# Performance work log

Hardware: AMD Instinct MI355X
Metric: run time of the kernel (lower is better)

Reference implementation:

```python
"""Hybrid diffusion / flow-matching backbone: DEPTH layers over latent tokens with a context prefix.

Inputs:
  x     (BATCH, SEQ, D_MODEL)      noisy latent tokens (flattened GRID_W-wide latent grid)
  c     (BATCH, D_MODEL)           per-sample conditioning vector (timestep + pooled condition)
  ctx   (BATCH, CTX_LEN, D_MODEL)  context tokens (un-noised prefix, no grid / no position)
  c_ctx (D_MODEL,)                 learned constant conditioning for context tokens
  plus per-layer weights stacked along a leading DEPTH axis.
Output:
  (BATCH, SEQ, D_MODEL) latent stream after the final RMSNorm.

Per layer (same weights for context and latent tokens, adaLN-modulated by c or c_ctx):
  1. half-step SwiGLU FFN (macaron, residual weight 1/2)
  2. parallel token mixing from ONE combined input projection:
       A: 2-D neighbourhood attention (8x16 clamped window, learned 2-D relative bias,
          axial rotary on latent q/k, plus all context keys in the same softmax)
       B: chunked spatial-gating MLP (gMLP), 128-position chunks, 4 channel groups
     each branch projected to D_MODEL, merged by per-channel sigmoid gates, one output projection
  3. half-step SwiGLU FFN (macaron, residual weight 1/2)
Final RMSNorm.
"""
import jax, jax.numpy as jnp
from jax import lax

D_MODEL = 1024
BATCH = 2
SEQ = 16384
DEPTH = 2

GRID_W = 64
CTX_LEN = 256
NA_HEADS = 8
HEAD_DIM = 64
NA_WIDTH = NA_HEADS * HEAD_DIM
WIN_H = 8
WIN_W = 16
SG_GROUPS = 4
SG_CHUNK = 128
SG_WIDTH = 512
D_FF = 2816
ROPE_THETA = 10000.0
EPS = 1e-6
N_MOD = 9
Q0, K0, V0 = 0, NA_WIDTH, 2 * NA_WIDTH
U0 = 3 * NA_WIDTH
VS0 = U0 + SG_WIDTH
G0 = VS0 + SG_WIDTH
IN_COLS = G0 + 2 * D_MODEL


def rmsnorm(t, g):
    tf = t.astype(jnp.float32)
    y = tf * lax.rsqrt(jnp.mean(tf * tf, axis=-1, keepdims=True) + EPS)
    return (y * g.astype(jnp.float32)).astype(t.dtype)


def layernorm(t, g, b):
    tf = t.astype(jnp.float32)
    mu = jnp.mean(tf, axis=-1, keepdims=True)
    var = jnp.mean(jnp.square(tf - mu), axis=-1, keepdims=True)
    y = (tf - mu) * lax.rsqrt(var + EPS)
    return (y * g.astype(jnp.float32) + b.astype(jnp.float32)).astype(t.dtype)


def modulate(t, g, shift, scale):
    return rmsnorm(t, g) * (1.0 + scale) + shift


def ada_mod(cond, w, b):
    m = jax.nn.silu(cond) @ w + b
    return jnp.moveaxis(m.reshape(cond.shape[0], N_MOD, D_MODEL), 1, 0)[:, :, None, :]


def swiglu(h, w_up, w_down):
    a, b = jnp.split(h @ w_up, 2, axis=-1)
    return (jax.nn.silu(a) * b) @ w_down


def ffn_sublayer(t, mod, i, g, w_up, w_down):
    h = modulate(t, g, mod[3 * i], mod[3 * i + 1])
    return t + 0.5 * mod[3 * i + 2] * swiglu(h, w_up, w_down)


def heads(t):
    return t.reshape(*t.shape[:-1], NA_HEADS, HEAD_DIM)


def axial_rope(t, rows, cols):
    n_freq = HEAD_DIM // 4
    freqs = ROPE_THETA ** (-jnp.arange(n_freq, dtype=jnp.float32) / n_freq)
    ang = jnp.concatenate([rows[:, None] * freqs, cols[:, None] * freqs], axis=-1)
    cos = jnp.cos(ang)[None, :, None, :]
    sin = jnp.sin(ang)[None, :, None, :]
    tf = t.astype(jnp.float32).reshape(*t.shape[:-1], HEAD_DIM // 2, 2)
    e, o = tf[..., 0], tf[..., 1]
    out = jnp.stack([e * cos - o * sin, e * sin + o * cos], axis=-1).reshape(t.shape)
    return out.astype(t.dtype)


def neighbourhood_attention(q, k, v, k_ctx, v_ctx, rpb):
    """2-D neighbourhood attention over the latent grid plus all context keys.
    q, k, v: (B, N, H, hd) latent; k_ctx, v_ctx: (B, CTX, H, hd); rpb: (H, 2*WIN_H-1, 2*WIN_W-1).
    Returns (B, N, H*hd)."""
    B, N, H, hd = q.shape
    rows = N // GRID_W
    win_h = min(WIN_H, rows)
    n_nb = win_h * WIN_W
    scale = hd ** -0.5
    qg = q.reshape(B, rows, GRID_W, H, hd)
    kg = k.reshape(B, rows, GRID_W, H, hd)
    vg = v.reshape(B, rows, GRID_W, H, hd)
    cols = jnp.arange(GRID_W)
    col_start = jnp.clip(cols - WIN_W // 2, 0, GRID_W - WIN_W)
    col_idx = col_start[:, None] + jnp.arange(WIN_W)[None, :]
    dc = col_idx - cols[:, None] + (WIN_W - 1)
    rpb_c = rpb[:, :, dc]

    def row_block(r):
        rs = jnp.clip(r - WIN_H // 2, 0, rows - win_h)
        q_r = lax.dynamic_index_in_dim(qg, r, axis=1, keepdims=False)
        k_rows = lax.dynamic_slice_in_dim(kg, rs, win_h, axis=1)
        v_rows = lax.dynamic_slice_in_dim(vg, rs, win_h, axis=1)
        k_nb = jnp.moveaxis(k_rows[:, :, col_idx], 2, 1).reshape(B, GRID_W, n_nb, H, hd)
        v_nb = jnp.moveaxis(v_rows[:, :, col_idx], 2, 1).reshape(B, GRID_W, n_nb, H, hd)
        dr = rs + jnp.arange(win_h) - r + (WIN_H - 1)
        bias = jnp.moveaxis(jnp.take(rpb_c, dr, axis=1), 2, 1).reshape(H, GRID_W, n_nb)
        s_nb = jnp.einsum('bqhd,bqkhd->bhqk', q_r, k_nb).astype(jnp.float32) * scale \
            + bias.astype(jnp.float32)
        s_ctx = jnp.einsum('bqhd,bkhd->bhqk', q_r, k_ctx).astype(jnp.float32) * scale
        p = jax.nn.softmax(jnp.concatenate([s_nb, s_ctx], axis=-1), axis=-1).astype(v.dtype)
        return (jnp.einsum('bhqk,bqkhd->bqhd', p[..., :n_nb], v_nb)
                + jnp.einsum('bhqk,bkhd->bqhd', p[..., n_nb:], v_ctx))

    out = lax.map(row_block, jnp.arange(rows))
    return jnp.moveaxis(out, 0, 1).reshape(B, N, H * hd)


def context_attention(q, k, v):
    B, L, H, hd = q.shape
    s = jnp.einsum('bqhd,bkhd->bhqk', q, k).astype(jnp.float32) * (hd ** -0.5)
    p = jax.nn.softmax(s, axis=-1).astype(v.dtype)
    return jnp.einsum('bhqk,bkhd->bqhd', p, v).reshape(B, L, H * hd)


def chunk_spatial_gating(u, v, ln_g, ln_b, w_s, b_s):
    B, N, _ = v.shape
    vn = layernorm(v, ln_g, ln_b).reshape(B, N // SG_CHUNK, SG_CHUNK, SG_GROUPS, SG_WIDTH // SG_GROUPS)
    s = jnp.einsum('gpq,bnqgc->bnpgc', w_s, vn) + b_s.T[None, None, :, :, None]
    return u * s.reshape(B, N, SG_WIDTH)


def merge_branches(o_a, o_b, g_logits, b_gate, w_pa, w_pb, w_o):
    g_a, g_b = jnp.split(jax.nn.sigmoid(g_logits + b_gate), 2, axis=-1)
    return (g_a * (o_a @ w_pa) + g_b * (o_b @ w_pb)) @ w_o


def setup_inputs(seed: int = 0) -> dict:
    key = jax.random.key(seed)
    ks = jax.random.split(key, 24)
    f32 = jnp.float32
    nrm = lambda k, shape, s: jax.random.normal(k, shape, f32) * s
    D, L = D_MODEL, DEPTH
    return {
        "x": nrm(ks[0], (BATCH, SEQ, D), 1.0),
        "c": nrm(ks[1], (BATCH, D), 1.0),
        "ctx": nrm(ks[2], (BATCH, CTX_LEN, D), 1.0),
        "c_ctx": nrm(ks[3], (D,), 1.0),
        "w_ada": nrm(ks[4], (L, D, N_MOD * D), 0.5 * D ** -0.5),
        "b_ada": nrm(ks[5], (L, N_MOD * D), 0.02),
        "norm_g": 1.0 + nrm(ks[6], (L, 3, D), 0.02),
        "w_ff1_up": nrm(ks[7], (L, D, 2 * D_FF), D ** -0.5),
        "w_ff1_down": nrm(ks[8], (L, D_FF, D), D_FF ** -0.5),
        "w_in": nrm(ks[9], (L, D, IN_COLS), D ** -0.5),
        "b_gate": nrm(ks[10], (L, 2 * D), 0.02),
        "rpb": nrm(ks[11], (L, NA_HEADS, 2 * WIN_H - 1, 2 * WIN_W - 1), 0.1),
        "ln_v_g": 1.0 + nrm(ks[12], (L, SG_WIDTH), 0.02),
        "ln_v_b": nrm(ks[13], (L, SG_WIDTH), 0.02),
        "w_s": nrm(ks[14], (L, SG_GROUPS, SG_CHUNK, SG_CHUNK), 0.5 * SG_CHUNK ** -0.5),
        "b_s": 1.0 + nrm(ks[15], (L, SG_GROUPS, SG_CHUNK), 0.02),
        "w_pa": nrm(ks[16], (L, NA_WIDTH, D), NA_WIDTH ** -0.5),
        "w_pb": nrm(ks[17], (L, SG_WIDTH, D), SG_WIDTH ** -0.5),
        "w_o": nrm(ks[18], (L, D, D), D ** -0.5),
        "w_ff2_up": nrm(ks[19], (L, D, 2 * D_FF), D ** -0.5),
        "w_ff2_down": nrm(ks[20], (L, D_FF, D), D_FF ** -0.5),
        "final_g": 1.0 + nrm(ks[21], (D,), 0.02),
    }


def reference(x, c, ctx, c_ctx, w_ada, b_ada, norm_g, w_ff1_up, w_ff1_down, w_in, b_gate,
              rpb, ln_v_g, ln_v_b, w_s, b_s, w_pa, w_pb, w_o, w_ff2_up, w_ff2_down, final_g):
    N = x.shape[1]
    t = jnp.arange(N)
    pos_r = (t // GRID_W).astype(jnp.float32)
    pos_c = (t % GRID_W).astype(jnp.float32)
    gelu = jax.nn.gelu

    for l in range(DEPTH):
        last = l == DEPTH - 1
        mx = ada_mod(c, w_ada[l], b_ada[l])
        mc = ada_mod(c_ctx[None, :], w_ada[l], b_ada[l])

        x = ffn_sublayer(x, mx, 0, norm_g[l, 0], w_ff1_up[l], w_ff1_down[l])
        ctx = ffn_sublayer(ctx, mc, 0, norm_g[l, 0], w_ff1_up[l], w_ff1_down[l])

        hx = modulate(x, norm_g[l, 1], mx[3], mx[4])
        hc = modulate(ctx, norm_g[l, 1], mc[3], mc[4])
        px = hx @ w_in[l]
        if last:
            pc = hc @ w_in[l][:, K0:U0]
            kc, vc = heads(pc[..., :NA_WIDTH]), heads(pc[..., NA_WIDTH:])
        else:
            pc = hc @ w_in[l]
            kc, vc = heads(pc[..., K0:V0]), heads(pc[..., V0:U0])

        qx = axial_rope(heads(px[..., Q0:K0]), pos_r, pos_c)
        kx = axial_rope(heads(px[..., K0:V0]), pos_r, pos_c)
        o_a = neighbourhood_attention(qx, kx, heads(px[..., V0:U0]), kc, vc, rpb[l])
        o_b = chunk_spatial_gating(gelu(px[..., U0:VS0]), gelu(px[..., VS0:G0]),
                                   ln_v_g[l], ln_v_b[l], w_s[l], b_s[l])
        x = x + mx[5] * merge_branches(o_a, o_b, px[..., G0:], b_gate[l], w_pa[l], w_pb[l], w_o[l])

        if not last:
            o_ac = context_attention(heads(pc[..., Q0:K0]), kc, vc)
            o_bc = chunk_spatial_gating(gelu(pc[..., U0:VS0]), gelu(pc[..., VS0:G0]),
                                        ln_v_g[l], ln_v_b[l], w_s[l], b_s[l])
            ctx = ctx + mc[5] * merge_branches(o_ac, o_bc, pc[..., G0:], b_gate[l],
                                               w_pa[l], w_pb[l], w_o[l])
            ctx = ffn_sublayer(ctx, mc, 2, norm_g[l, 2], w_ff2_up[l], w_ff2_down[l])

        x = ffn_sublayer(x, mx, 2, norm_g[l, 2], w_ff2_up[l], w_ff2_down[l])

    return rmsnorm(x, final_g)
```

## Files before the change

kernel.hip:

```cpp
#include <hip/hip_runtime.h>
#include <hip/hip_cooperative_groups.h>
#include <cstdio>
#include <cstdint>
#include <cmath>
namespace pg8 {
#define PG8_LAS __attribute__((address_space(3)))
typedef unsigned short bf16_t;
typedef short bf16x8 __attribute__((ext_vector_type(8)));
typedef float f32x4 __attribute__((ext_vector_type(4)));
typedef unsigned u32x4 __attribute__((ext_vector_type(4)));
constexpr int BM = 256, BK = 64, HALF = 128, HTB = HALF * BK * 2  , STAGE_BYTES = 8 * HTB, NXCD = 8, WGM = 4;

__host__ __device__ __forceinline__ int lds_byte(int r, int c) { const int st = (r >> 4) * 2 + (c >> 5), rr = r & 15, cc = c & 31, ob = rr * 64 + cc * 2; return st * 1024 + (ob ^ (((ob >> 9) & 1) << 5)); }
__host__ __device__ __forceinline__ void stage_rc(int b, int& R, int& C) { const int st = b / 1024, sb = b % 1024, swz = sb ^ (((sb >> 9) & 1) << 5); R = (st >> 1) * 16 + swz / 64; C = (st & 1) * 32 + (swz % 64) / 2; }
__host__ __device__ __forceinline__ int perm32(int rho) { const int n = rho >> 4, i = rho & 15; return 8 * (i >> 2) + 4 * n + (i & 3); }

struct Unit { int pm, pn; };
struct Gemm { const bf16_t* A; const bf16_t* Bt; int M, N, K; };

struct StaticOrder {
    int nM, nN, nwg, G, c;
    __host__ __device__ void init(int M, int N, int G_, int c_) { nM = M / BM; nN = N / BM; nwg = nM * nN; G = G_; c = c_; }
    __host__ __device__ bool next(int i, Unit& u) const {
        const long L = (long)i * G + c; if (L >= nwg) return false;
        int wgid = (int)L; { const int q = nwg / NXCD, r = nwg % NXCD, xcd = wgid % NXCD, off = wgid / NXCD; wgid = (xcd < r ? xcd * (q + 1) : r * (q + 1) + (xcd - r) * q) + off; }
        const int nig = WGM * nN, gid = wgid / nig, fm = gid * WGM, gsz = (nM - fm) < WGM ? (nM - fm) : WGM;
        u.pm = fm + ((wgid % nig) % gsz); u.pn = (wgid % nig) / gsz; return true;
    }
    __device__ __forceinline__ void a_ready(const Unit&) const {}
    __device__ __forceinline__ void done(const Unit&) const {}
};

__device__ __forceinline__ unsigned cvt_pk_bf16(float lo, float hi) { unsigned r; asm volatile("v_cvt_pk_bf16_f32 %0, %1, %2" : "=v"(r) : "v"(lo), "v"(hi)); return r; }
constexpr int D_ = 1024, MX_ = 32768, MALL_ = 33280, DFF_ = 2816;
typedef float f32x2 __attribute__((ext_vector_type(2)));
__device__ __forceinline__ float fast_sigmoid(float x) { return __builtin_amdgcn_rcpf(1.0f + __builtin_amdgcn_exp2f(-1.4426950408889634f * x)); }
__device__ __forceinline__ float silu_f(float x) { return x * fast_sigmoid(x); }
__device__ __forceinline__ float gelu_tanh(float x) { const float u = 1.5957691216057308f * (x + 0.044715f * x * x * x); return x * fast_sigmoid(u); }
__device__ __forceinline__ float bf2f(unsigned short b) { return __uint_as_float(((unsigned)b) << 16); }
__device__ __forceinline__ float bflo(unsigned w) { return __uint_as_float(w << 16); }
__device__ __forceinline__ float bfhi(unsigned w) { return __uint_as_float(w & 0xffff0000u); }
__device__ __forceinline__ unsigned short f2bf_rne(float f) { unsigned u = __float_as_uint(f); return (unsigned short)((u + 0x7fffu + ((u >> 16) & 1u)) >> 16); }

__device__ __forceinline__ u32x4 quad_swap(unsigned lo0, unsigned lo1, unsigned hi0, unsigned hi1, int fq, int& coloff) {
    const bool odd = fq & 1;
    const unsigned s0 = odd ? lo0 : hi0, s1 = odd ? lo1 : hi1;
    const unsigned r0 = (unsigned)__shfl_xor((int)s0, 16), r1 = (unsigned)__shfl_xor((int)s1, 16);
    coloff = odd ? 16 + 4 * (fq - 1) : 4 * fq;
    u32x4 o; o.x = odd ? r0 : lo0; o.y = odd ? r1 : lo1; o.z = odd ? hi0 : r0; o.w = odd ? hi1 : r1; return o;
}

struct EpiSwiGLU {
    static constexpr bool PERM = true, AFTER_DRAIN = false;
    bf16_t* O;
    __device__ __forceinline__ void operator()(const f32x4 (&acc)[2][2][4][2], const Unit& u, int wr, int wc, int fr, int fq) const {
        const int row0 = u.pm * BM + wr * 64 + fr, col0 = u.pn * HALF + wc * 32 + 8 * fq;
#pragma unroll
        for (int ai = 0; ai < 2; ++ai)
#pragma unroll
            for (int m = 0; m < 4; ++m) {
                bf16_t* p = O + (size_t)(row0 + ai * HALF + m * 16) * DFF_ + col0;
                const f32x4 a0 = acc[ai][0][m][0], a1 = acc[ai][0][m][1], b0 = acc[ai][1][m][0], b1 = acc[ai][1][m][1];
                float h[8];
#pragma unroll
// ... 231 lines not shown
            PG8_WAIT_L(8); PG8_BAR; PG8_WAIT_L(0); PG8_MMA(0, 0, At, B0); PG8_BAR; PG8_SCHED;
            PG8_LDB(B1, 0, 1); PG8_STAGE(PG8_SB(0, 0), b2, voffB);
            PG8_BAR; PG8_WAIT_L(0); PG8_MMA(0, 1, At, B1); PG8_BAR;
            PG8_LDA(At, 0, 1); PG8_STAGE(PG8_SA(0, 0), a2, voffA);
            PG8_BAR; PG8_WAIT_L(0); PG8_MMA(1, 0, At, B0); PG8_BAR; PG8_SCHED;
            PG8_STAGE(PG8_SB(0, 1), b2 + hstep, voffB);
            PG8_WAIT_V(6); PG8_BAR; PG8_MMA(1, 1, At, B1); PG8_BAR;
            PG8_LDB(B0, 1, 0); PG8_SCHED; PG8_LDA(At, 1, 0); PG8_STAGE(PG8_SA(0, 1), a2 + hstep, voffA);
            PG8_WAIT_L(8); PG8_BAR; PG8_WAIT_L(0); PG8_MMA(0, 0, At, B0); PG8_BAR; PG8_SCHED;
            PG8_LDB(B1, 1, 1); PG8_STAGE(PG8_SB(1, 0), b3, voffB);
            PG8_BAR; PG8_WAIT_L(0); PG8_MMA(0, 1, At, B1); PG8_BAR;
            PG8_LDA(At, 1, 1); PG8_STAGE(PG8_SA(1, 0), a3, voffA);
            PG8_BAR; PG8_WAIT_L(0); PG8_MMA(1, 0, At, B0); PG8_BAR; PG8_SCHED;
            PG8_STAGE(PG8_SB(1, 1), b3 + hstep, voffB);
            PG8_WAIT_V(6); PG8_BAR; PG8_MMA(1, 1, At, B1); PG8_BAR;
            }
        }
        if constexpr (ALIGN_EPI) { if (wr == 0) PG8_BAR; }
        if constexpr (!Epi::AFTER_DRAIN) { E(acc, cur, wr, wc, fr, fq); S.done(cur); }
        if (!has_next) break;
#pragma unroll
        for (int a = 0; a < 2; ++a)
#pragma unroll
            for (int b = 0; b < 2; ++b)
#pragma unroll
                for (int m = 0; m < 4; ++m)
#pragma unroll
                    for (int n = 0; n < 2; ++n) acc[a][b][m][n] = (f32x4){0.f, 0.f, 0.f, 0.f};
        cur = nxt; cA = nA; cB = nB; ++ui;
        if constexpr (ALIGN_EPI) { if (wr == 1) PG8_BAR; }
    }
    PG8_WAIT_V(0);
    if constexpr (!ALIGN_EPI) { if (wr == 0) PG8_BAR; }
    PG8_BAR;
    if constexpr (Epi::AFTER_DRAIN) { E.fused(acc, cur, wr, wc, fr, fq, lds, wid, lane); S.done(cur); }
#undef PG8_SA
#undef PG8_SB
#undef PG8_STAGE
#undef PG8_LDA
#undef PG8_LDB
#undef PG8_MMA
#undef PG8_WAIT_V
#undef PG8_WAIT_L
#undef PG8_BAR
#undef PG8_SCHED
}
}

namespace cg = cooperative_groups;
using pg8::bf16_t; using pg8::bf16x8; using pg8::f32x4; using pg8::u32x4;
#define LAS __attribute__((address_space(3)))
typedef unsigned u32x2 __attribute__((ext_vector_type(2)));
constexpr int D = 1024, MX = 32768, MALL = 33280, DFF = 2816, INC = 4608;
constexpr int NWAVES = 8, NTHREADS = 512, LDS_BYTES = 147456 + 256;
constexpr float EPS = 1e-6f, LOG2E = 1.4426950408889634f, QSCALE = 0.125f * 1.4426950408889634f;

constexpr size_t MiB = 1u << 20;
constexpr size_t CTL_MOD = 0;
constexpr size_t CTL_STATS = 221184;
constexpr size_t CTL_ROPE = 753664;
constexpr size_t CTL_CNT = 794624;
constexpr size_t CTL_BAR = 802816;
constexpr size_t CTL_XBAR = 819200;
constexpr size_t CTL_BYTES = 1 * MiB;
constexpr int LDS_BARST = 147456;
static_assert(CTL_STATS == 2 * 3 * 9216 * 4 && CTL_ROPE == CTL_STATS + 2 * 33280 * 2 * 4 && CTL_CNT == CTL_ROPE + 320 * 128 && CTL_CNT + 8 * 256 <= CTL_BYTES, "ctl map");
constexpr size_t WS_W = 1 * MiB, W_LAYER = 49 * MiB;
constexpr size_t W_UP1 = 0, W_DN1 = 11 * MiB, W_IN = W_DN1 + 5 * MiB + MiB / 2, W_PAB = W_IN + 9 * MiB, W_O = W_PAB + 4 * MiB, W_UP2 = W_O + 2 * MiB, W_DN2 = W_UP2 + 11 * MiB, W_S = W_DN2 + 5 * MiB + MiB / 2;
static_assert(W_S + 131072 <= W_LAYER, "weights map");
constexpr size_t WS_XC = WS_W + 2 * W_LAYER;
constexpr size_t WS_H = WS_XC + 2 * MiB;
constexpr size_t WS_MIX = WS_H + 65 * MiB;
constexpr size_t WS_QU = WS_MIX;
constexpr size_t WS_KB = WS_QU + 65 * MiB;
constexpr size_t WS_VT = WS_KB + 32 * MiB + MiB / 2;
constexpr size_t WS_VST = WS_VT + 32 * MiB + MiB / 2;
constexpr size_t WS_GT = WS_VST + 32 * MiB + MiB / 2;
constexpr size_t WS_END = WS_GT + 130 * MiB;
constexpr size_t WS_MRG = WS_KB;
constexpr size_t WS_G = WS_MIX;
static_assert((size_t)MALL * DFF * 2 <= WS_END - WS_MIX && WS_END <= 512 * MiB, "ws map");

struct Args { const float* in[22]; float* out; unsigned char* ws; };
typedef const __attribute__((address_space(4))) unsigned long long* kptr_t;
#define GAS __attribute__((address_space(1)))
#define KPTR(T, i) ((T*)(GAS T*)kp[(i)])

__device__ __forceinline__ float wave_sum(float v) {
#pragma unroll
    for (int o = 1; o < 64; o <<= 1) v += __shfl_xor(v, o);
    return v;
}
typedef float f32x2_t __attribute__((ext_vector_type(2))); typedef __bf16 bf16x2_t __attribute__((ext_vector_type(2)));
__device__ __forceinline__ unsigned cvtpk_s(float lo, float hi) { f32x2_t v = {lo, hi}; bf16x2_t b = __builtin_convertvector(v, bf16x2_t); return __builtin_bit_cast(unsigned, b); }
#define LDS_WAIT() asm volatile("s_waitcnt lgkmcnt(0)" ::: "memory")

__device__ __forceinline__ void transpose_item(const float* W, int N, bf16_t* WT, int ldw, int drow0, int dk0, LAS float* scr, int k0, int n0, int lane) {
#pragma unroll 8
    for (int i = 0; i < 32; ++i) { const int kk = 2 * i + (lane >> 5); scr[kk * 33 + (lane & 31)] = W[(size_t)(k0 + kk) * N + n0 + (lane & 31)]; }
    LDS_WAIT(); asm volatile("" ::: "memory");
    const int c = lane & 7;
#pragma unroll
    for (int j = 0; j < 4; ++j) { const int n = (lane >> 3) + 8 * j; const LAS float* s = scr + (8 * c) * 33 + n;
        u32x4 o; o.x = cvtpk_s(s[0 * 33], s[1 * 33]); o.y = cvtpk_s(s[2 * 33], s[3 * 33]); o.z = cvtpk_s(s[4 * 33], s[5 * 33]); o.w = cvtpk_s(s[6 * 33], s[7 * 33]);
        *(u32x4*)(WT + (size_t)(drow0 + n) * ldw + dk0 + k0 + 8 * c) = o; }
    LDS_WAIT(); asm volatile("" ::: "memory");
}
__device__ __forceinline__ int up_row(int n0) { return n0 < DFF ? 256 * (n0 / 128) + (n0 % 128) : 256 * ((n0 - DFF) / 128) + 128 + ((n0 - DFF) % 128); }

constexpr int IT_UP = 16 * 176, IT_DN = 44 * 32, IT_IN = 16 * 144, IT_P = 8 * 32, IT_O = 16 * 32, IT_Z = 2048, IT_S = 128;
constexpr int IT_LAYER = 2 * IT_UP + 2 * IT_DN + IT_IN + 2 * IT_P + IT_O + IT_Z + IT_S;
constexpr int IT_ADA = 2 * 36 * 16, IT_XC = 2048, IT_ROPE = 80;
constexpr int IT_TOTAL = IT_ADA + 2 * IT_LAYER + IT_XC + IT_ROPE;

__device__ __forceinline__ void prologue(const kptr_t kp, LAS float* scr, int gw, int NGW, int lane) {
    unsigned char* ws = KPTR(unsigned char, 23);
    for (int it = gw; it < IT_TOTAL; it += NGW) {
        int r = it;
// ... 28 lines not shown
            if (r < IT_UP) { const int kb = r / 176, nb = r % 176; transpose_item(KPTR(const float, 19) + (size_t)l * D * 2 * DFF, 2 * DFF, (bf16_t*)(wl + W_UP2), D, up_row(32 * nb), 0, scr, 64 * kb, 32 * nb, lane); continue; } r -= IT_UP;
            if (r < IT_DN) { const int kb = r / 32, nb = r % 32; transpose_item(KPTR(const float, 20) + (size_t)l * DFF * D, D, (bf16_t*)(wl + W_DN2), DFF, 32 * nb, 0, scr, 64 * kb, 32 * nb, lane); continue; } r -= IT_DN;
            if (r < IT_Z) {
                const int zk0 = ((r & 255) < 128) ? 512 : 0;
                *(u32x4*)((bf16_t*)(wl + W_PAB) + (size_t)r * D + zk0 + 8 * lane) = (u32x4){0u, 0u, 0u, 0u}; continue; } r -= IT_Z;
            {
                const float* s = KPTR(const float, 14) + (size_t)l * 65536 + (size_t)(r * 64 + lane) * 8; const f32x4 v0 = *(const f32x4*)s, v1 = *(const f32x4*)(s + 4);
                u32x4 o; o.x = cvtpk_s(v0[0], v0[1]); o.y = cvtpk_s(v0[2], v0[3]); o.z = cvtpk_s(v1[0], v1[1]); o.w = cvtpk_s(v1[2], v1[3]);
                *(u32x4*)((bf16_t*)(wl + W_S) + (size_t)(r * 64 + lane) * 8) = o; continue; }
        }
        r -= 2 * IT_LAYER;
        if (r < IT_XC) { const size_t idx = (size_t)(r * 64 + lane) * 4; *(f32x4*)((float*)(ws + WS_XC) + idx) = *(const f32x4*)(KPTR(const float, 2) + idx); continue; }
        r -= IT_XC;
        {
            const int id = r * 64 + lane, pos = id >> 4, j = id & 15; const int p = pos < 256 ? pos : pos - 256;
            const float freq = powf(10000.0f, -(float)j / 16.0f); const float ang = (float)p * freq;
            float* t = (float*)(ws + CTL_ROPE) + (size_t)id * 2; t[0] = cosf(ang); t[1] = sinf(ang);
        }
    }
}

__device__ __forceinline__ void modpass(const float* xs_main, const float* xs_ctx, const float* mod_l, const float* g, int i, bf16_t* H, int nrows, int gw, int NGW, int lane) {
    for (int row = gw; row < nrows; row += NGW) {
        const float* xr = row < MX ? xs_main + (size_t)row * D : xs_ctx + (size_t)(row - MX) * D;
        const int cond = row < 16384 ? 0 : (row < MX ? 1 : 2);
        const float* shift = mod_l + cond * 9216 + 3 * i * 1024; const float* scale = shift + 1024;
        f32x4 v[4]; float ss = 0.f;
#pragma unroll
        for (int j = 0; j < 4; ++j) { v[j] = *(const f32x4*)(xr + 4 * lane + 256 * j); ss += (v[j][0] * v[j][0] + v[j][1] * v[j][1]) + (v[j][2] * v[j][2] + v[j][3] * v[j][3]); }
        const float rstd = 1.0f / sqrtf(wave_sum(ss) * (1.0f / D) + EPS);
#pragma unroll
        for (int j = 0; j < 4; ++j) {
            const int c = 4 * lane + 256 * j; const f32x4 gg = *(const f32x4*)(g + c), sc = *(const f32x4*)(scale + c), sh = *(const f32x4*)(shift + c);
            const f32x4 o = v[j] * rstd * gg * (sc + 1.0f) + sh;
            u32x2 w; w.x = cvtpk_s(o[0], o[1]); w.y = cvtpk_s(o[2], o[3]);
            *(u32x2*)(H + (size_t)row * D + c) = w;
        }
    }
}
__device__ __forceinline__ void final_norm(float* out, const float* g, int gw, int NGW, int lane) {
    for (int row = gw; row < MX; row += NGW) {
        float* xr = out + (size_t)row * D; f32x4 v[4]; float ss = 0.f;
#pragma unroll
        for (int j = 0; j < 4; ++j) { v[j] = *(const f32x4*)(xr + 4 * lane + 256 * j); ss += (v[j][0] * v[j][0] + v[j][1] * v[j][1]) + (v[j][2] * v[j][2] + v[j][3] * v[j][3]); }
        const float rstd = 1.0f / sqrtf(wave_sum(ss) * (1.0f / D) + EPS);
#pragma unroll
        for (int j = 0; j < 4; ++j) { const int c = 4 * lane + 256 * j; *(f32x4*)(xr + c) = v[j] * rstd * *(const f32x4*)(g + c); }
    }
}

#define MFMA16(a, b, c) __builtin_amdgcn_mfma_f32_16x16x32_bf16((a), (b), (c), 0, 0, 0)
__device__ __forceinline__ int wq_next(unsigned* cnt, int lane) { unsigned v = 0u; if (lane == 0) v = atomicAdd(cnt, 1u); return (int)__builtin_amdgcn_readfirstlane(v); }

__device__ __forceinline__ void attn_unit(int u, const bf16_t* KB, const bf16_t* VT, const bf16_t* QU, bf16_t* OB, const LAS float* rpb_l, LAS unsigned char* ot, int lane_) {
    int lane = lane_; asm volatile("" : "+v"(lane));
    const int fr = lane & 15, fq = lane >> 4;
    const bool isx = u < 16384;
    int b, h, cb, r = 0, qrow0, rs = 0, c0 = 0;
    if (isx) { cb = u & 3; h = (u >> 2) & 7; r = (u >> 5) & 255; b = u >> 13; qrow0 = b * 16384 + r * 64 + 16 * cb; rs = min(max(r - 4, 0), 248); c0 = (cb == 0) ? 0 : (cb == 1 ? 8 : (cb == 2 ? 24 : 32)); }
    else { const int uu = u - 16384; cb = uu & 3; h = (uu >> 2) & 7; const int rg = (uu >> 5) & 3; b = uu >> 7; qrow0 = MX + b * 256 + rg * 64 + 16 * cb; }
    bf16x8 bq0, bq1; { const bf16_t* qp = QU + (size_t)(qrow0 + fr) * 1024 + h * 64 + 8 * fq; bq0 = *(const bf16x8*)qp; bq1 = *(const bf16x8*)(qp + 32); }
    const int kk0 = 8 * (fr >> 2) + (fr & 3);
    const f32x4 z4 = {0.f, 0.f, 0.f, 0.f};
    const float NEG = -INFINITY;
    f32x4 st[8][2];
    f32x4 o[4] = {z4, z4, z4, z4};
    float m = NEG, l = 0.f;
    bf16x8 fb[32];
#define ATTN_SB() __builtin_amdgcn_sched_barrier(0)
    if (isx) {
        const bf16_t* kp0 = KB + ((size_t)h * MALL + (b * 16384 + rs * 64 + c0 + kk0)) * 64 + 8 * fq;
#pragma unroll
        for (int i = 0; i < 8; ++i)
#pragma unroll
            for (int t = 0; t < 2; ++t) { const bf16_t* kp = kp0 + (size_t)(i * 64 + 4 * t) * 64; fb[i * 4 + t * 2] = *(const bf16x8*)kp; fb[i * 4 + t * 2 + 1] = *(const bf16x8*)(kp + 32); }
        ATTN_SB();
#pragma unroll
        for (int i = 0; i < 8; ++i)
#pragma unroll
            for (int t = 0; t < 2; ++t) { f32x4 s = MFMA16(fb[i * 4 + t * 2], bq0, z4); s = MFMA16(fb[i * 4 + t * 2 + 1], bq1, s); st[i][t] = s; }
        ATTN_SB();
        const bf16_t* vp0 = VT + ((size_t)(((b * 16384 + rs * 64 + c0) >> 3) + fq) * 512 + h * 64 + fr) * 8;
#pragma unroll
        for (int i = 0; i < 8; ++i)
#pragma unroll
            for (int dt = 0; dt < 4; ++dt) fb[i * 4 + dt] = *(const bf16x8*)(vp0 + (size_t)(i * 8 * 512 + dt * 16) * 8);
        ATTN_SB();
        const int c = 16 * cb + fr, cs = min(max(c - 8, 0), 48); const LAS float* rp = rpb_l + h * 465 + (rs - r + 7) * 31;
#pragma unroll
        for (int t = 0; t < 2; ++t)
#pragma unroll
            for (int e = 0; e < 4; ++e) { const int kc = c0 + 8 * fq + 4 * t + e; const bool valid = (kc >= cs) && (kc < cs + 16); const int dc = min(max(kc - c + 15, 0), 30);
                float bz[8];
#pragma unroll
                for (int i = 0; i < 8; ++i) bz[i] = rp[i * 31 + dc];
                asm volatile("" : "+v"(bz[0]), "+v"(bz[1]), "+v"(bz[2]), "+v"(bz[3]), "+v"(bz[4]), "+v"(bz[5]), "+v"(bz[6]), "+v"(bz[7]));
#pragma unroll
                for (int i = 0; i < 8; ++i) st[i][t][e] = valid ? st[i][t][e] + bz[i] : NEG; }
#pragma unroll
        for (int g = 0; g < 8; ++g)
#pragma unroll
            for (int t = 0; t < 2; ++t) m = fmaxf(m, fmaxf(fmaxf(st[g][t][0], st[g][t][1]), fmaxf(st[g][t][2], st[g][t][3])));
        m = fmaxf(m, __shfl_xor(m, 16)); m = fmaxf(m, __shfl_xor(m, 32));
#pragma unroll
        for (int g = 0; g < 8; ++g)
#pragma unroll
            for (int t = 0; t < 2; ++t)
#pragma unroll
                for (int e = 0; e < 4; ++e) { const float p = __builtin_amdgcn_exp2f(st[g][t][e] - m); st[g][t][e] = p; l += p; }
        ATTN_SB();
#pragma unroll
        for (int i = 0; i < 8; ++i) {
            u32x4 pw; pw.x = cvtpk_s(st[i][0][0], st[i][0][1]); pw.y = cvtpk_s(st[i][0][2], st[i][0][3]); pw.z = cvtpk_s(st[i][1][0], st[i][1][1]); pw.w = cvtpk_s(st[i][1][2], st[i][1][3]);
            const bf16x8 pa = __builtin_bit_cast(bf16x8, pw);
#pragma unroll
            for (int dt = 0; dt < 4; ++dt) o[dt] = MFMA16(pa, fb[i * 4 + dt], o[dt]);
        }
        ATTN_SB();
    }
    {
        const bf16_t* kp0 = KB + ((size_t)h * MALL + (MX + b * 256 + kk0)) * 64 + 8 * fq;
#pragma unroll
        for (int j = 0; j < 8; ++j)
#pragma unroll
            for (int t = 0; t < 2; ++t) { const bf16_t* kp = kp0 + (size_t)(32 * j + 4 * t) * 64; fb[j * 4 + t * 2] = *(const bf16x8*)kp; fb[j * 4 + t * 2 + 1] = *(const bf16x8*)(kp + 32); }
        ATTN_SB();
#pragma unroll
        for (int j = 0; j < 8; ++j)
#pragma unroll
            for (int t = 0; t < 2; ++t) { f32x4 s = MFMA16(fb[j * 4 + t * 2], bq0, z4); s = MFMA16(fb[j * 4 + t * 2 + 1], bq1, s); st[j][t] = s; }
        ATTN_SB();
        const bf16_t* vp0 = VT + ((size_t)(((MX + b * 256) >> 3) + fq) * 512 + h * 64 + fr) * 8;
#pragma unroll
        for (int j = 0; j < 8; ++j)
#pragma unroll
            for (int dt = 0; dt < 4; ++dt) fb[j * 4 + dt] = *(const bf16x8*)(vp0 + (size_t)(j * 4 * 512 + dt * 16) * 8);
        ATTN_SB();
        float m2 = NEG;
#pragma unroll
        for (int g = 0; g < 8; ++g)
#pragma unroll
            for (int t = 0; t < 2; ++t) m2 = fmaxf(m2, fmaxf(fmaxf(st[g][t][0], st[g][t][1]), fmaxf(st[g][t][2], st[g][t][3])));
        m2 = fmaxf(m2, __shfl_xor(m2, 16)); m2 = fmaxf(m2, __shfl_xor(m2, 32));
        const float mn = fmaxf(m, m2);
        const float alpha = __builtin_amdgcn_exp2f(m - mn);
        l *= alpha;
#pragma unroll
        for (int e = 0; e < 4; ++e) { const float aq = __shfl(alpha, 4 * fq + e);
#pragma unroll
            for (int dt = 0; dt < 4; ++dt) o[dt][e] *= aq; }
#pragma unroll
        for (int g = 0; g < 8; ++g)
#pragma unroll
            for (int t = 0; t < 2; ++t)
#pragma unroll
                for (int e = 0; e < 4; ++e) { const float p = __builtin_amdgcn_exp2f(st[g][t][e] - mn); st[g][t][e] = p; l += p; }
        ATTN_SB();
#pragma unroll
        for (int j = 0; j < 8; ++j) {
            u32x4 pw; pw.x = cvtpk_s(st[j][0][0], st[j][0][1]); pw.y = cvtpk_s(st[j][0][2], st[j][0][3]); pw.z = cvtpk_s(st[j][1][0], st[j][1][1]); pw.w = cvtpk_s(st[j][1][2], st[j][1][3]);
            const bf16x8 pa = __builtin_bit_cast(bf16x8, pw);
#pragma unroll
            for (int dt = 0; dt < 4; ++dt) o[dt] = MFMA16(pa, fb[j * 4 + dt], o[dt]);
        }
    }
    __builtin_amdgcn_sched_barrier(0);
    l += __shfl_xor(l, 16); l += __shfl_xor(l, 32);
    const float inv = 1.0f / l;
    asm volatile("" ::: "memory");
#pragma unroll
    for (int e = 0; e < 4; ++e) { const float il = __shfl(inv, 4 * fq + e);
#pragma unroll
        for (int dt = 0; dt < 4; ++dt) *(LAS unsigned short*)(ot + (4 * fq + e) * 128 + (dt * 16 + fr) * 2) = pg8::f2bf_rne(o[dt][e] * il); }
    asm volatile("" ::: "memory");
#pragma unroll
    for (int k = 0; k < 2; ++k) { const int p = lane + 64 * k, q = p >> 3, dc = p & 7;
        const u32x4 w = *(const LAS u32x4*)(ot + q * 128 + dc * 16);
        *(u32x4*)(OB + (size_t)(qrow0 + q) * 1024 + h * 64 + dc * 8) = w; }
    asm volatile("" ::: "memory");
}

template <int NMT> __device__ __forceinline__ void sg_unit(int chunk, int g, int cofs, const bf16_t* VST, const bf16_t* QU, bf16_t* OB, const float* stats, const float* lng, const float* lnb, const bf16_t* WSb, const float* bs, int lane_) {
    int lane = lane_; asm volatile("" : "+v"(lane));
    const int fr = lane & 15, fq = lane >> 4;
    const int R0 = chunk < 256 ? chunk * 128 : MX + (chunk - 256) * 128;
    const int ch0 = g * 128 + cofs;
    u32x4 raw[NMT][4]; pg8::f32x2 sv[4][8];
#pragma unroll
    for (int ks = 0; ks < 4; ++ks) {
// ... 165 lines not shown


__device__ __forceinline__ void gbar(int k, int word = 0) {
    asm volatile("s_waitcnt vmcnt(0)" ::: "memory");
    __syncthreads();
    if (threadIdx.x == 0) {
        const kptr_t kp = kargs(); unsigned* cnt = (unsigned*)(KPTR(unsigned char, 23) + CTL_BAR) + word;
        __builtin_amdgcn_fence(__ATOMIC_RELEASE, "agent");
        asm volatile("s_waitcnt vmcnt(0)" ::: "memory");
        (void)__hip_atomic_fetch_add(cnt, 1u, __ATOMIC_RELAXED, __HIP_MEMORY_SCOPE_AGENT);
        const unsigned target = (unsigned)(k + 1) * gridDim.x;
        unsigned sp = 0u;
        while (__hip_atomic_load(cnt, __ATOMIC_RELAXED, __HIP_MEMORY_SCOPE_AGENT) < target) { __builtin_amdgcn_s_sleep(1); if (++sp > (1u << 24)) break; }
        __builtin_amdgcn_fence(__ATOMIC_ACQUIRE, "agent");
        asm volatile("s_waitcnt vmcnt(0)" ::: "memory");
    }
    __syncthreads();
}
#ifdef PROBE_SYNC
#define GSYNC(j) do { gbar(2 * (L * 11 + (j))); gbar(2 * (L * 11 + (j)) + 1); } while (0)
#else
__device__ __forceinline__ void xbar(LAS unsigned char* lds) {
    const kptr_t kp = kargs(); XcdBarrier b; b.bar = (unsigned*)(KPTR(unsigned char, 23) + CTL_XBAR); b.x = xb_xcc_id(); b.st = (volatile LAS unsigned*)(lds + LDS_BARST);
    xcd_barrier(b);
}
#define GSYNC(j) xbar(lds)
#endif
template <int L> __device__ __forceinline__ void layer_fwd(cg::grid_group& grid, LAS unsigned char* lds) {
    constexpr int Mr = (L == 0) ? MALL : MX;
    constexpr size_t WL = WS_W + (size_t)L * W_LAYER, MODL = CTL_MOD + (size_t)L * 3 * 9216 * 4, STL = CTL_STATS + (size_t)L * MALL * 2 * 4;
    { PH_BEGIN(); modpass(L == 0 ? KIN(0) : KOUT(), (const float*)(ws + WS_XC), (const float*)(ws + MODL), KIN(6) + (size_t)(L * 3 + 0) * D, 0, (bf16_t*)(ws + WS_H), MALL, gw, NGW, lane); }
    GSYNC(0);
    { PH_BEGIN(); run_gemm(lds, (const bf16_t*)(ws + WS_H), (const bf16_t*)(ws + WL + W_UP1), MALL, 2 * DFF, D, pg8::EpiSwiGLU{(bf16_t*)(ws + WS_G)}); }
    GSYNC(1);
    { PH_BEGIN(); run_gemm(lds, (const bf16_t*)(ws + WS_G), (const bf16_t*)(ws + WL + W_DN1), MX, D, DFF,
                           pg8::EpiResid{L == 0 ? KIN(0) : KOUT(), (const float*)(ws + WS_XC), KOUT(), (float*)(ws + WS_XC), (const float*)(ws + MODL) + 2 * 1024, 0.5f}); }
    { PH_BEGIN(); ctx_resid_gemm((const bf16_t*)(ws + WS_G), (const bf16_t*)(ws + WL + W_DN1), DFF, (float*)(ws + WS_XC), (const float*)(ws + MODL) + 2 * 9216 + 2 * 1024, 0.5f, gw, NGW, lane); }
    GSYNC(2);
    { PH_BEGIN(); modpass(KOUT(), (const float*)(ws + WS_XC), (const float*)(ws + MODL), KIN(6) + (size_t)(L * 3 + 1) * D, 1, (bf16_t*)(ws + WS_H), MALL, gw, NGW, lane); }
    GSYNC(3);
    { PH_BEGIN(); run_gemm(lds, (const bf16_t*)(ws + WS_H), (const bf16_t*)(ws + WL + W_IN), MALL, INC, D,
                           pg8::EpiWin{(bf16_t*)(ws + WS_QU), (bf16_t*)(ws + WS_KB), (bf16_t*)(ws + WS_VT), (bf16_t*)(ws + WS_VST), (bf16_t*)(ws + WS_GT), KIN(10) + (size_t)L * 2048,
                                       (const f32x4*)(ws + CTL_ROPE), (const f32x4*)(ws + CTL_ROPE) + 256 * 8, (float*)(ws + STL), QSCALE, lds + 131072}); }
    GSYNC(4);
#ifdef PROBE_ATTN
    constexpr int NREP_ATTN = 2;
#else
    constexpr int NREP_ATTN = 1;
#endif
#pragma unroll 1
    for (int rep = 0; rep < NREP_ATTN; ++rep) { PH_BEGIN();
        if (rep > 0) gbar(L, 64);
        unsigned* cnt_attn = (unsigned*)(ws + CTL_CNT) + 64 * (2 * L) + 256 * rep;
        constexpr int nat = (L == 0) ? 16384 + 256 : 16384;
        { const float* rg = KIN(11) + (size_t)L * 8 * 465; for (int i = threadIdx.x; i < 8 * 465; i += NTHREADS) ((LAS float*)lds)[i] = rg[i] * LOG2E; }
        __syncthreads();
        const bool stat = gridDim.x == 256; const int lw = (blockIdx.x >> 3) * 8 + wave, qbase = stat ? 16384 : 0;
#pragma unroll 1
        for (int it = 0; ; ++it) {
            int u;
            if (stat && it < 8) { const int pair = it * 8 + (lw >> 5), bb = pair >> 5, rr = 32 * (blockIdx.x & 7) + (pair & 31); u = (bb << 13) | (rr << 5) | (lw & 31); }
            else { u = qbase + wq_next(cnt_attn, lane); if (u >= nat) break; }
            attn_unit(u, (const bf16_t*)(ws + WS_KB), (const bf16_t*)(ws + WS_VT), (const bf16_t*)(ws + WS_QU), (bf16_t*)(ws + WS_H), (const LAS float*)lds, lds + 16384 + wave * 2048, lane);
        }
    }
    { PH_BEGIN();
        unsigned* cnt_sg = (unsigned*)(ws + CTL_CNT) + 64 * (2 * L + 1);
        const bf16_t* VSTp = (const bf16_t*)(ws + WS_VST); const bf16_t* QUp = (const bf16_t*)(ws + WS_QU); bf16_t* OBp = (bf16_t*)(ws + WS_H); const float* stp = (const float*)(ws + STL); const bf16_t* wsb = (const bf16_t*)(ws + WL + W_S);
        for (int u = gw; u < 2048; u += NGW) sg_unit<4>(u >> 3, (u >> 1) & 3, (u & 1) * 64, VSTp, QUp, OBp, stp, KIN(12) + L * 512, KIN(13) + L * 512, wsb, KIN(15) + L * 512, lane);
        if (L == 0)
            for (;;) { const int u = wq_next(cnt_sg, lane); if (u >= 64) break; sg_unit<2>(256 + (u >> 4), (u >> 2) & 3, (u & 3) * 32, VSTp, QUp, OBp, stp, KIN(12) + L * 512, KIN(13) + L * 512, wsb, KIN(15) + L * 512, lane); }
    }
    GSYNC(5);
    { PH_BEGIN(); run_gemm(lds, (const bf16_t*)(ws + WS_H), (const bf16_t*)(ws + WL + W_PAB), Mr, 2048, D, pg8::EpiMerge{(const bf16_t*)(ws + WS_GT), (bf16_t*)(ws + WS_MRG)}); }
    GSYNC(6);
    { PH_BEGIN(); run_gemm(lds, (const bf16_t*)(ws + WS_MRG), (const bf16_t*)(ws + WL + W_O), MX, D, D,
                           pg8::EpiResid{KOUT(), (const float*)(ws + WS_XC), KOUT(), (float*)(ws + WS_XC), (const float*)(ws + MODL) + 5 * 1024, 1.0f}); }
    if (L == 0) { PH_BEGIN(); ctx_resid_gemm((const bf16_t*)(ws + WS_MRG), (const bf16_t*)(ws + WL + W_O), D, (float*)(ws + WS_XC), (const float*)(ws + MODL) + 2 * 9216 + 5 * 1024, 1.0f, gw, NGW, lane); }
    GSYNC(7);
    { PH_BEGIN(); modpass(KOUT(), (const float*)(ws + WS_XC), (const float*)(ws + MODL), KIN(6) + (size_t)(L * 3 + 2) * D, 2, (bf16_t*)(ws + WS_H), Mr, gw, NGW, lane); }
    GSYNC(8);
    { PH_BEGIN(); run_gemm(lds, (const bf16_t*)(ws + WS_H), (const bf16_t*)(ws + WL + W_UP2), Mr, 2 * DFF, D, pg8::EpiSwiGLU{(bf16_t*)(ws + WS_G)}); }
    GSYNC(9);
    { PH_BEGIN(); run_gemm(lds, (const bf16_t*)(ws + WS_G), (const bf16_t*)(ws + WL + W_DN2), MX, D, DFF,
                           pg8::EpiResid{KOUT(), (const float*)(ws + WS_XC), KOUT(), (float*)(ws + WS_XC), (const float*)(ws + MODL) + 8 * 1024, 0.5f}); }
    if (L == 0) { PH_BEGIN(); ctx_resid_gemm((const bf16_t*)(ws + WS_G), (const bf16_t*)(ws + WL + W_DN2), DFF, (float*)(ws + WS_XC), (const float*)(ws + MODL) + 2 * 9216 + 8 * 1024, 0.5f, gw, NGW, lane); }
    GSYNC(10);
}

__global__ void __launch_bounds__(NTHREADS, 2) mega_fwd(Args a) {
    extern __shared__ __attribute__((aligned(16))) unsigned char lds_raw[];
    cg::grid_group grid = cg::this_grid();
    LAS unsigned char* lds = (LAS unsigned char*)lds_raw;
    if (threadIdx.x < 2) ((volatile LAS unsigned*)(lds + LDS_BARST))[threadIdx.x] = 0u;
    __syncthreads();
    { const kptr_t kp = kargs(); (void)xcd_barrier_post((unsigned*)(KPTR(unsigned char, 23) + CTL_XBAR), (volatile LAS unsigned*)(lds + LDS_BARST)); }
    { PH_BEGIN(); prologue(kp, (LAS float*)(lds + wave * 16384), gw, NGW, lane); }
    if (gridDim.y == 0x7fffffffu) grid.sync();
    xbar(lds);
    layer_fwd<0>(grid, lds);
    layer_fwd<1>(grid, lds);
    { PH_BEGIN(); final_norm(KOUT(), KIN(21), gw, NGW, lane); }
}

extern "C" void kernel_launch(void* const* d_in, const int* in_sizes, int n_in, void* d_out, int out_size, void* d_ws, size_t ws_size, hipStream_t stream) {
    static int grid = 0;
    if (grid == 0) {
        if (n_in != 22 || out_size != MX * D || ws_size < WS_END) { fprintf(stderr, "kernel_launch: unexpected problem (n_in %d, out %d, ws %zu)\n", n_in, out_size, ws_size); grid = -1; return; }
        int dev = 0, cus = 0, per_cu = 0;
        hipGetDevice(&dev); hipDeviceGetAttribute(&cus, hipDeviceAttributeMultiprocessorCount, dev);
        if (hipFuncSetAttribute((const void*)mega_fwd, hipFuncAttributeMaxDynamicSharedMemorySize, LDS_BYTES) != hipSuccess) { fprintf(stderr, "kernel_launch: hipFuncSetAttribute failed\n"); grid = -1; return; }
        if (hipOccupancyMaxActiveBlocksPerMultiprocessor(&per_cu, (const void*)mega_fwd, NTHREADS, LDS_BYTES) != hipSuccess || per_cu < 1) { fprintf(stderr, "kernel_launch: occupancy query gave %d\n", per_cu); per_cu = 1; }
        (void)hipGetLastError();
        grid = cus * per_cu;
        fprintf(stderr, "kernel_launch: grid %d (cus %d x %d)\n", grid, cus, per_cu);
    }
    if (grid < 0) return;
    hipMemsetAsync((char*)d_ws, 0, CTL_BYTES, stream);
    Args a{};
    for (int i = 0; i < 22; ++i) a.in[i] = (const float*)d_in[i];
    a.out = (float*)d_out; a.ws = (unsigned char*)d_ws;
    void* args[] = {&a};
    hipError_t e = hipLaunchCooperativeKernel((const void*)mega_fwd, dim3(grid), dim3(NTHREADS), args, LDS_BYTES, stream);
    if (e != hipSuccess) fprintf(stderr, "cooperative launch failed: %s (grid %d)\n", hipGetErrorString(e), grid);
}
```

Before: 4.109 ms.

## Stage context K/V in LDS and statically schedule neighbourhood-attention units

Context keys and values for two heads per batch are loaded cooperatively into swizzled LDS, and each attention unit reads its context fragments from LDS instead of global memory. The dynamic atomic work queue is replaced by a fixed static assignment of latent and context attention units per workgroup and wave, with LDS enlarged to hold the staged K/V. The GEMM group-M swizzle width is also raised from 4 to 8. The static schedule forces a grid of exactly 256 workgroups, removes load balancing, and adds block-wide syncs per batch.

```diff
diff --git a/kernel.hip b/kernel.hip
--- a/kernel.hip
+++ b/kernel.hip
@@ -9,7 +9,7 @@
 typedef short bf16x8 __attribute__((ext_vector_type(8)));
 typedef float f32x4 __attribute__((ext_vector_type(4)));
 typedef unsigned u32x4 __attribute__((ext_vector_type(4)));
-constexpr int BM = 256, BK = 64, HALF = 128, HTB = HALF * BK * 2  , STAGE_BYTES = 8 * HTB, NXCD = 8, WGM = 4;
+constexpr int BM = 256, BK = 64, HALF = 128, HTB = HALF * BK * 2  , STAGE_BYTES = 8 * HTB, NXCD = 8, WGM = 8;
 
 __host__ __device__ __forceinline__ int lds_byte(int r, int c) { const int st = (r >> 4) * 2 + (c >> 5), rr = r & 15, cc = c & 31, ob = rr * 64 + cc * 2; return st * 1024 + (ob ^ (((ob >> 9) & 1) << 5)); }
 __host__ __device__ __forceinline__ void stage_rc(int b, int& R, int& C) { const int st = b / 1024, sb = b % 1024, swz = sb ^ (((sb >> 9) & 1) << 5); R = (st >> 1) * 16 + swz / 64; C = (st & 1) * 32 + (swz % 64) / 2; }
@@ -347,7 +347,7 @@
 #define LAS __attribute__((address_space(3)))
 typedef unsigned u32x2 __attribute__((ext_vector_type(2)));
 constexpr int D = 1024, MX = 32768, MALL = 33280, DFF = 2816, INC = 4608;
-constexpr int NWAVES = 8, NTHREADS = 512, LDS_BYTES = 147456 + 256;
+constexpr int NWAVES = 8, NTHREADS = 512, LDS_BYTES = 163840;
 constexpr float EPS = 1e-6f, LOG2E = 1.4426950408889634f, QSCALE = 0.125f * 1.4426950408889634f;
 
 constexpr size_t MiB = 1u << 20;
@@ -358,7 +358,9 @@
 constexpr size_t CTL_BAR = 802816;
 constexpr size_t CTL_XBAR = 819200;
 constexpr size_t CTL_BYTES = 1 * MiB;
-constexpr int LDS_BARST = 147456;
+constexpr int LDS_BARST = 163840 - 64;
+constexpr int LDS_CK = 0, LDS_CV = 65536, LDS_RPB = 131072, LDS_OT = 145952;
+static_assert(LDS_OT + 16384 <= LDS_BARST && LDS_RPB + 8 * 465 * 4 <= LDS_OT, "attention LDS map");
 static_assert(CTL_STATS == 2 * 3 * 9216 * 4 && CTL_ROPE == CTL_STATS + 2 * 33280 * 2 * 4 && CTL_CNT == CTL_ROPE + 320 * 128 && CTL_CNT + 8 * 256 <= CTL_BYTES, "ctl map");
 constexpr size_t WS_W = 1 * MiB, W_LAYER = 49 * MiB;
 constexpr size_t W_UP1 = 0, W_DN1 = 11 * MiB, W_IN = W_DN1 + 5 * MiB + MiB / 2, W_PAB = W_IN + 9 * MiB, W_O = W_PAB + 4 * MiB, W_UP2 = W_O + 2 * MiB, W_DN2 = W_UP2 + 11 * MiB, W_S = W_DN2 + 5 * MiB + MiB / 2;
@@ -493,7 +495,7 @@
 #define MFMA16(a, b, c) __builtin_amdgcn_mfma_f32_16x16x32_bf16((a), (b), (c), 0, 0, 0)
 __device__ __forceinline__ int wq_next(unsigned* cnt, int lane) { unsigned v = 0u; if (lane == 0) v = atomicAdd(cnt, 1u); return (int)__builtin_amdgcn_readfirstlane(v); }
 
-__device__ __forceinline__ void attn_unit(int u, const bf16_t* KB, const bf16_t* VT, const bf16_t* QU, bf16_t* OB, const LAS float* rpb_l, LAS unsigned char* ot, int lane_) {
+__device__ __forceinline__ void attn_unit(int u, const bf16_t* KB, const bf16_t* VT, const bf16_t* QU, bf16_t* OB, const LAS float* rpb_l, LAS unsigned char* ot, const LAS unsigned char* ckl, const LAS unsigned char* cvl, int lane_) {
     int lane = lane_; asm volatile("" : "+v"(lane));
     const int fr = lane & 15, fq = lane >> 4;
     const bool isx = u < 16384;
@@ -560,22 +562,27 @@
         ATTN_SB();
     }
     {
-        const bf16_t* kp0 = KB + ((size_t)h * MALL + (MX + b * 256 + kk0)) * 64 + 8 * fq;
-#pragma unroll
-        for (int j = 0; j < 8; ++j)
-#pragma unroll
-            for (int t = 0; t < 2; ++t) { const bf16_t* kp = kp0 + (size_t)(32 * j + 4 * t) * 64; fb[j * 4 + t * 2] = *(const bf16x8*)kp; fb[j * 4 + t * 2 + 1] = *(const bf16x8*)(kp + 32); }
+        {
+            const int sw = (fr >> 2) * 2 + ((fr >> 1) & 1);
+            const LAS unsigned char* k0 = ckl + kk0 * 128 + ((fq ^ sw) << 4); const LAS unsigned char* k1 = ckl + kk0 * 128 + (((fq + 4) ^ sw) << 4);
+#pragma unroll
+            for (int j = 0; j < 8; ++j)
+#pragma unroll
+                for (int t = 0; t < 2; ++t) { fb[j * 4 + t * 2] = *(const LAS bf16x8*)(k0 + j * 4096 + t * 512); fb[j * 4 + t * 2 + 1] = *(const LAS bf16x8*)(k1 + j * 4096 + t * 512); }
+        }
         ATTN_SB();
 #pragma unroll
         for (int j = 0; j < 8; ++j)
 #pragma unroll
             for (int t = 0; t < 2; ++t) { f32x4 s = MFMA16(fb[j * 4 + t * 2], bq0, z4); s = MFMA16(fb[j * 4 + t * 2 + 1], bq1, s); st[j][t] = s; }
         ATTN_SB();
-        const bf16_t* vp0 = VT + ((size_t)(((MX + b * 256) >> 3) + fq) * 512 + h * 64 + fr) * 8;
-#pragma unroll
-        for (int j = 0; j < 8; ++j)
-#pragma unroll
-            for (int dt = 0; dt < 4; ++dt) fb[j * 4 + dt] = *(const bf16x8*)(vp0 + (size_t)(j * 4 * 512 + dt * 16) * 8);
+        {
+            const LAS unsigned char* v0 = cvl + fr * 512;
+#pragma unroll
+            for (int j = 0; j < 8; ++j) { const int xo = ((4 * j + fq) ^ fr) << 4;
+#pragma unroll
+                for (int dt = 0; dt < 4; ++dt) fb[j * 4 + dt] = *(const LAS bf16x8*)(v0 + dt * 8192 + xo); }
+        }
         ATTN_SB();
         float m2 = NEG;
 #pragma unroll
@@ -847,16 +854,35 @@
     for (int rep = 0; rep < NREP_ATTN; ++rep) { PH_BEGIN();
         if (rep > 0) gbar(L, 64);
         unsigned* cnt_attn = (unsigned*)(ws + CTL_CNT) + 64 * (2 * L) + 256 * rep;
-        constexpr int nat = (L == 0) ? 16384 + 256 : 16384;
-        { const float* rg = KIN(11) + (size_t)L * 8 * 465; for (int i = threadIdx.x; i < 8 * 465; i += NTHREADS) ((LAS float*)lds)[i] = rg[i] * LOG2E; }
+        { const float* rg = KIN(11) + (size_t)L * 8 * 465; for (int i = threadIdx.x; i < 8 * 465; i += NTHREADS) ((LAS float*)(lds + LDS_RPB))[i] = rg[i] * LOG2E; }
         __syncthreads();
-        const bool stat = gridDim.x == 256; const int lw = (blockIdx.x >> 3) * 8 + wave, qbase = stat ? 16384 : 0;
+        const bf16_t* KBp = (const bf16_t*)(ws + WS_KB); const bf16_t* VTp = (const bf16_t*)(ws + WS_VT); const bf16_t* QUp = (const bf16_t*)(ws + WS_QU); bf16_t* OBp = (bf16_t*)(ws + WS_H);
+        const LAS float* rpbl = (const LAS float*)(lds + LDS_RPB); LAS unsigned char* otl = lds + LDS_OT + wave * 2048;
+        const int lw = (blockIdx.x >> 3) * 8 + wave, xcd = blockIdx.x & 7, hp = (blockIdx.x >> 3) & 3;
 #pragma unroll 1
-        for (int it = 0; ; ++it) {
-            int u;
-            if (stat && it < 8) { const int pair = it * 8 + (lw >> 5), bb = pair >> 5, rr = 32 * (blockIdx.x & 7) + (pair & 31); u = (bb << 13) | (rr << 5) | (lw & 31); }
-            else { u = qbase + wq_next(cnt_attn, lane); if (u >= nat) break; }
-            attn_unit(u, (const bf16_t*)(ws + WS_KB), (const bf16_t*)(ws + WS_VT), (const bf16_t*)(ws + WS_QU), (bf16_t*)(ws + WS_H), (const LAS float*)lds, lds + 16384 + wave * 2048, lane);
+        for (int s = 0; s < 10; ++s) {
+            const int bb = s / 5, k = s - 5 * bb;
+            int u, hs;
+            if (k == 0) {
+                __syncthreads();
+                const int h0 = hp * 2; int tid = threadIdx.x; asm volatile("" : "+v"(tid));
+#pragma unroll
+                for (int i = 0; i < 8; ++i) { const int ca = tid + 512 * i, hq = ca >> 11, ci = ca & 2047, key = ci >> 3, c = ci & 7;
+                    const u32x4 v = *(const u32x4*)(KBp + ((size_t)(h0 + hq) * MALL + (MX + bb * 256 + key)) * 64 + c * 8);
+                    *(LAS u32x4*)(lds + LDS_CK + hq * 32768 + key * 128 + ((c ^ ((((key >> 3) & 3) * 2) + ((key >> 1) & 1))) << 4)) = v; }
+#pragma unroll
+                for (int i = 0; i < 8; ++i) { const int ca = tid + 512 * i, hq = ca >> 11, ci = ca & 2047, blk = ci >> 6, d = ci & 63;
+                    const u32x4 v = *(const u32x4*)(VTp + ((size_t)(((MX + bb * 256) >> 3) + blk) * 512 + (h0 + hq) * 64 + d) * 8);
+                    *(LAS u32x4*)(lds + LDS_CV + hq * 32768 + d * 512 + ((blk ^ (d & 15)) << 4)) = v; }
+                __syncthreads();
+            }
+            if (k < 4) { const int pair = (bb * 4 + k) * 8 + (lw >> 5), rr = 32 * xcd + (pair & 31); u = (bb << 13) | (rr << 5) | (lw & 31); hs = wave >> 2; }
+            else {
+                if (L != 0 || xcd >= 4 || wave != 0) continue;
+                const int idx = xcd * 8 + (blockIdx.x >> 5); hs = idx >> 4;
+                u = 16384 + (bb << 7) + (((idx >> 2) & 3) << 5) + ((hp * 2 + hs) << 2) + (idx & 3);
+            }
+            attn_unit(u, KBp, VTp, QUp, OBp, rpbl, otl, lds + LDS_CK + hs * 32768, lds + LDS_CV + hs * 32768, lane);
         }
     }
     { PH_BEGIN();
@@ -908,6 +934,7 @@
         if (hipOccupancyMaxActiveBlocksPerMultiprocessor(&per_cu, (const void*)mega_fwd, NTHREADS, LDS_BYTES) != hipSuccess || per_cu < 1) { fprintf(stderr, "kernel_launch: occupancy query gave %d\n", per_cu); per_cu = 1; }
         (void)hipGetLastError();
         grid = cus * per_cu;
+        if (grid != 256) { fprintf(stderr, "kernel_launch: this kernel is built for exactly 256 co-resident workgroups (256 CUs x 1), got %d; nothing launched\n", grid); grid = -1; return; }
         fprintf(stderr, "kernel_launch: grid %d (cus %d x %d)\n", grid, cus, per_cu);
     }
     if (grid < 0) return;
```

Result: faster. 3.953 ms (-3.8%).
